# Optimization experiments

Hardware: AMD Instinct MI355X
Metric: run time of the kernel (lower is better)

## Reference

```python
"""Hybrid bidirectional encoder trunk: 4 interleaved layers (multi-scale pooling mixer / 2-D neighbourhood attention), each followed by a squared-ReLU MLP, pre-RMSNorm, plain residuals, final RMSNorm.
The same parameter arrays are applied to two request groups.
Inputs:  x_prompt (BATCH, SEQ, D_MODEL), x_sample (DEC_BATCH, DEC_SEQ, D_MODEL), weights.
Outputs: (y_prompt (BATCH, SEQ, D_MODEL), y_sample (DEC_BATCH, DEC_SEQ, D_MODEL)).
"""
import jax, jax.numpy as jnp
from jax import lax
import numpy as np

D_MODEL = 1024
BATCH = 32
SEQ = 2048
DEPTH = 4
DEC_BATCH = 16
DEC_SEQ = 4096

GRID_W = 64
N_MIXERS = 2
POOL_WINDOWS = (2, 4, 8, 16)
N_POOL_GROUPS = 4
POOL_GROUP = D_MODEL // N_POOL_GROUPS
N_HEADS = 16
HEAD_DIM = D_MODEL // N_HEADS
WIN_ROWS = 8
WIN_COLS = 16
Q_BLOCK_COLS = 16
K_BLOCK_COLS = Q_BLOCK_COLS + WIN_COLS
N_COL_BLOCKS = GRID_W // Q_BLOCK_COLS
D_FF = 4 * D_MODEL
RMS_EPS = 1e-6
NEG_INF = -1e30
N_POOL_LAYERS = (DEPTH + 1) // 2
N_ATTN_LAYERS = DEPTH // 2


def rms_norm(x, g):
    xf = x.astype(jnp.float32)
    y = xf * lax.rsqrt(jnp.mean(xf * xf, axis=-1, keepdims=True) + RMS_EPS)
    return (y * g.astype(jnp.float32)).astype(x.dtype)


def pool_mixer(h, w_groups, scale):
    b, s, _ = h.shape
    hg = h.reshape(b, s, N_POOL_GROUPS, POOL_GROUP).astype(jnp.float32)
    cs = jnp.concatenate([jnp.zeros((b, 1, N_POOL_GROUPS, POOL_GROUP), jnp.float32),
                          jnp.cumsum(hg, axis=1)], axis=1)
    t = jnp.arange(s)[:, None]
    w = jnp.array(POOL_WINDOWS, dtype=jnp.int32)[None, :]
    lo = jnp.clip(t - w // 2, 0, s - 1)
    hi = jnp.clip(t + w // 2 - 1, 0, s - 1)
    g_idx = jnp.arange(N_POOL_GROUPS)[None, :]
    window_sum = cs[:, hi + 1, g_idx, :] - cs[:, lo, g_idx, :]
    count = (hi - lo + 1).astype(jnp.float32)[None, :, :, None]
    pooled = (window_sum / count - hg).astype(h.dtype)
    mixed = jnp.einsum('bsgc,gcd->bsgd', pooled, w_groups)
    return mixed.reshape(b, s, D_MODEL) * scale


def _column_structure():
    qc = np.arange(GRID_W).reshape(N_COL_BLOCKS, Q_BLOCK_COLS)
    kb_start = np.clip(np.arange(N_COL_BLOCKS) * Q_BLOCK_COLS - WIN_COLS // 2, 0, GRID_W - K_BLOCK_COLS)
    kc = kb_start[:, None] + np.arange(K_BLOCK_COLS)[None, :]
    win_start = np.clip(qc - WIN_COLS // 2, 0, GRID_W - WIN_COLS)
    col_valid = (kc[:, None, :] >= win_start[:, :, None]) & (kc[:, None, :] < win_start[:, :, None] + WIN_COLS)
    dc_idx = np.clip(kc[:, None, :] - qc[:, :, None] + WIN_COLS - 1, 0, 2 * WIN_COLS - 2)
    return kc, col_valid, dc_idx


def neighborhood_attention(h, w_qkv, w_o, rpb):
    b, s, _ = h.shape
    rows = s // GRID_W
    kr = min(WIN_ROWS, rows)
    qkv = h @ w_qkv
    q, k, v = jnp.split(qkv, 3, axis=-1)
    q = q.reshape(b, rows, GRID_W, N_HEADS, HEAD_DIM) * (HEAD_DIM ** -0.5)
    k = k.reshape(b, rows, GRID_W, N_HEADS, HEAD_DIM)
    v = v.reshape(b, rows, GRID_W, N_HEADS, HEAD_DIM)
    kc_np, col_valid_np, dc_idx_np = _column_structure()
    kc = jnp.asarray(kc_np)
    col_valid = jnp.asarray(col_valid_np)[:, :, None, :]
    dc_idx = jnp.asarray(dc_idx_np)[:, :, None, :]

    def row_block(args):
        r, q_row = args
        r0 = jnp.clip(r - kr // 2, 0, rows - kr)
        k_rows = lax.dynamic_slice_in_dim(k, r0, kr, axis=1)
        v_rows = lax.dynamic_slice_in_dim(v, r0, kr, axis=1)
        k_blk = k_rows[:, :, kc]
        v_blk = v_rows[:, :, kc]
        qb = q_row.reshape(b, N_COL_BLOCKS, Q_BLOCK_COLS, N_HEADS, HEAD_DIM)
        sc = jnp.einsum('bjqhd,brjchd->bhjqrc', qb, k_blk,
                        preferred_element_type=jnp.float32)
        dr_idx = (r0 + jnp.arange(kr) - r + WIN_ROWS - 1)[None, None, :, None]
        bias = rpb[:, dr_idx, dc_idx]
        sc = jnp.where(col_valid, sc + bias[None].astype(jnp.float32), NEG_INF)
        p = jax.nn.softmax(sc, axis=(-2, -1)).astype(v.dtype)
        o = jnp.einsum('bhjqrc,brjchd->bjqhd', p, v_blk)
        return o.reshape(b, GRID_W, D_MODEL)

    out = lax.map(row_block, (jnp.arange(rows), jnp.moveaxis(q, 1, 0)))
    out = jnp.moveaxis(out, 0, 1).reshape(b, s, D_MODEL)
    return out @ w_o


def trunk(x, norm_mix, pool_w, pool_scale, w_qkv, rpb, w_o, norm_mlp, w_up, w_down, norm_final):
    for i in range(DEPTH):
        h = rms_norm(x, norm_mix[i])
        j = i // N_MIXERS
        if i % N_MIXERS == 0:
            x = x + pool_mixer(h, pool_w[j], pool_scale[j])
        else:
            x = x + neighborhood_attention(h, w_qkv[j], w_o[j], rpb[j])
        h = rms_norm(x, norm_mlp[i])
        x = x + jnp.square(jax.nn.relu(h @ w_up[i])) @ w_down[i]
    return rms_norm(x, norm_final)


def setup_inputs(seed: int = 0) -> dict:
    key = jax.random.key(seed)
    ks = jax.random.split(key, 12)
    f32 = jnp.float32
    return {
        "x_prompt": jax.random.normal(ks[0], (BATCH, SEQ, D_MODEL), f32),
        "x_sample": jax.random.normal(ks[1], (DEC_BATCH, DEC_SEQ, D_MODEL), f32),
        "norm_mix": 1.0 + 0.02 * jax.random.normal(ks[2], (DEPTH, D_MODEL), f32),
        "pool_w": jax.random.normal(ks[3], (N_POOL_LAYERS, N_POOL_GROUPS, POOL_GROUP, POOL_GROUP), f32) * POOL_GROUP ** -0.5,
        "pool_scale": 1.0 + 0.02 * jax.random.normal(ks[4], (N_POOL_LAYERS, D_MODEL), f32),
        "w_qkv": jax.random.normal(ks[5], (N_ATTN_LAYERS, D_MODEL, 3 * D_MODEL), f32) * D_MODEL ** -0.5,
        "rpb": 0.1 * jax.random.normal(ks[6], (N_ATTN_LAYERS, N_HEADS, 2 * WIN_ROWS - 1, 2 * WIN_COLS - 1), f32),
        "w_o": jax.random.normal(ks[7], (N_ATTN_LAYERS, D_MODEL, D_MODEL), f32) * D_MODEL ** -0.5,
        "norm_mlp": 1.0 + 0.02 * jax.random.normal(ks[8], (DEPTH, D_MODEL), f32),
        "w_up": jax.random.normal(ks[9], (DEPTH, D_MODEL, D_FF), f32) * D_MODEL ** -0.5,
        "w_down": jax.random.normal(ks[10], (DEPTH, D_FF, D_MODEL), f32) * D_FF ** -0.5,
        "norm_final": 1.0 + 0.02 * jax.random.normal(ks[11], (D_MODEL,), f32),
    }


def reference(x_prompt, x_sample, norm_mix, pool_w, pool_scale, w_qkv, rpb, w_o, norm_mlp, w_up, w_down, norm_final):
    y_prompt = trunk(x_prompt, norm_mix, pool_w, pool_scale, w_qkv, rpb, w_o, norm_mlp, w_up, w_down, norm_final)
    y_sample = trunk(x_sample, norm_mix, pool_w, pool_scale, w_qkv, rpb, w_o, norm_mlp, w_up, w_down, norm_final)
    return (y_prompt, y_sample)
```

## Files before the change

kernel.hip:

```cpp
#include <hip/hip_runtime.h>
#include <hip/hip_cooperative_groups.h>
#include <cstdio>
#include <cstdint>
namespace cg = cooperative_groups;
namespace pg8 {
#define PG8_LAS __attribute__((address_space(3)))
typedef unsigned short bf16_t;
typedef short bf16x8 __attribute__((ext_vector_type(8)));
typedef float f32x4 __attribute__((ext_vector_type(4)));
typedef unsigned u32x4 __attribute__((ext_vector_type(4)));
constexpr int BM = 256, BK = 64, HALF = 128, HTB = HALF * BK * 2  , STAGE_BYTES = 8 * HTB, NXCD = 8, WGM = 8;

__host__ __device__ __forceinline__ int lds_byte(int r, int c) { const int st = (r >> 4) * 2 + (c >> 5), rr = r & 15, cc = c & 31, ob = rr * 64 + cc * 2; return st * 1024 + (ob ^ (((ob >> 9) & 1) << 5)); }
__host__ __device__ __forceinline__ void stage_rc(int b, int& R, int& C) { const int st = b / 1024, sb = b % 1024, swz = sb ^ (((sb >> 9) & 1) << 5); R = (st >> 1) * 16 + swz / 64; C = (st & 1) * 32 + (swz % 64) / 2; }
__host__ __device__ __forceinline__ int perm32(int rho) { const int n = rho >> 4, i = rho & 15; return 8 * (i >> 2) + 4 * n + (i & 3); }

struct Unit { int pm, pn; };
struct Gemm { const bf16_t* A; const bf16_t* Bt; int M, N, K; size_t a_pn_stride; };

struct StaticOrder {
    int nM, nN, nwg, G, c;
    __host__ __device__ void init(int M, int N, int G_, int c_) { nM = M / BM; nN = N / BM; nwg = nM * nN; G = G_; c = c_; }
    __host__ __device__ bool next(int i, Unit& u) const {
        const long L = (long)i * G + c; if (L >= nwg) return false;
        int wgid = (int)L; { const int q = nwg / NXCD, r = nwg % NXCD, xcd = wgid % NXCD, off = wgid / NXCD; wgid = (xcd < r ? xcd * (q + 1) : r * (q + 1) + (xcd - r) * q) + off; }
        const int nig = WGM * nN, gid = wgid / nig, fm = gid * WGM, gsz = (nM - fm) < WGM ? (nM - fm) : WGM;
        u.pm = fm + ((wgid % nig) % gsz); u.pn = (wgid % nig) / gsz; return true;
    }
    __device__ __forceinline__ void a_ready(const Unit&) const {}
    __device__ __forceinline__ void done(const Unit&) const {}
};

__device__ __forceinline__ unsigned cvt_pk_bf16(float lo, float hi) { unsigned r; asm volatile("v_cvt_pk_bf16_f32 %0, %1, %2" : "=v"(r) : "v"(lo), "v"(hi)); return r; }
typedef float f32x2 __attribute__((ext_vector_type(2)));
template <int ACT, bool RS> struct EpiBf16 {
    static constexpr bool PERM = true, AFTER_DRAIN = false;
    bf16_t* O; int ldc; int split_cols; size_t split_stride; float scale0; const float* st;
    __device__ __forceinline__ void operator()(const f32x4 (&acc)[2][2][4][2], const Unit& u, int wr, int wc, int fr, int fq) const {
        const int row0 = u.pm * BM + wr * 64 + fr; int colt = u.pn * BM; bf16_t* base = O;
        float sc = 1.f; bool kplane = false;
        if (split_cols) { const int t = colt / split_cols; base += (size_t)t * split_stride; colt -= t * split_cols; if (t == 0) sc = scale0; kplane = (t == 1); }
        const size_t kprows = split_stride / 1024;
        const int col0 = colt + wc * 32 + 8 * fq;
        f32x4 pv[2][4];
        if (RS) {
#pragma unroll
            for (int ai = 0; ai < 2; ++ai)
#pragma unroll
                for (int m = 0; m < 4; ++m) pv[ai][m] = *(const f32x4*)(st + (size_t)(row0 + ai * HALF + m * 16) * 16 + 4 * fq);
            __builtin_amdgcn_sched_barrier(0);
        }
#pragma unroll
        for (int ai = 0; ai < 2; ++ai)
#pragma unroll
            for (int m = 0; m < 4; ++m) { const int row = row0 + ai * HALF + m * 16; bf16_t* rowp = base + (size_t)row * ldc + col0;
                float f = sc;
                if (RS) { float ss = (pv[ai][m][0] + pv[ai][m][1]) + (pv[ai][m][2] + pv[ai][m][3]); ss += __shfl_xor(ss, 16); ss += __shfl_xor(ss, 32);
                    const float r = __builtin_amdgcn_rsqf(ss * (1.0f / 1024.0f) + 1e-6f); f *= (ACT == 2) ? r * r : r; }
#pragma unroll
                for (int bj = 0; bj < 2; ++bj) { f32x4 v0 = acc[ai][bj][m][0], v1 = acc[ai][bj][m][1];
                    if (ACT == 2) {
#pragma unroll
                        for (int e = 0; e < 4; ++e) { const float a = fmaxf(v0[e], 0.f), b = fmaxf(v1[e], 0.f); v0[e] = a * a; v1[e] = b * b; } }
                    v0 = v0 * f; v1 = v1 * f; u32x4 w; w.x = cvt_pk_bf16(v0[0], v0[1]); w.y = cvt_pk_bf16(v0[2], v0[3]); w.z = cvt_pk_bf16(v1[0], v1[1]); w.w = cvt_pk_bf16(v1[2], v1[3]);
                    if (kplane) *(u32x4*)(base + ((size_t)(((colt >> 6) + 2 * bj + (wc >> 1)) * 8 + (wc & 1) * 4 + fq) * kprows + row) * 8) = w;
                    else *(u32x4*)(rowp + bj * HALF) = w; } }
    }
};
struct EpiRes {
    static constexpr bool PERM = true, AFTER_DRAIN = false;
    const float* base; float* out; bf16_t* xn; float* st; int ldc; const float* rs;
    __device__ __forceinline__ void operator()(const f32x4 (&acc)[2][2][4][2], const Unit& u, int wr, int wc, int fr, int fq) const {
        const int col0 = u.pn * BM + wc * 32 + 8 * fq;
#pragma unroll
        for (int ai = 0; ai < 2; ++ai) {
            f32x4 rp[4];
            if (rs) {
#pragma unroll
                for (int m = 0; m < 4; ++m) rp[m] = *(const f32x4*)(rs + (size_t)(u.pm * BM + ai * HALF + wr * 64 + m * 16 + fr) * 16 + 4 * fq);
            }
            f32x4 bs[4][2][2];
#pragma unroll
            for (int m = 0; m < 4; ++m) { const size_t off = (size_t)(u.pm * BM + ai * HALF + wr * 64 + m * 16 + fr) * ldc + col0;
#pragma unroll
                for (int bj = 0; bj < 2; ++bj) { bs[m][bj][0] = *(const f32x4*)(base + off + bj * HALF); bs[m][bj][1] = *(const f32x4*)(base + off + bj * HALF + 4); } }
            __builtin_amdgcn_sched_barrier(0);
#pragma unroll
            for (int m = 0; m < 4; ++m) { const int row = u.pm * BM + ai * HALF + wr * 64 + m * 16 + fr; const size_t off = (size_t)row * ldc + col0; float ss = 0.f;
                float f = 1.f;
                if (rs) { float q = (rp[m][0] + rp[m][1]) + (rp[m][2] + rp[m][3]); q += __shfl_xor(q, 16); q += __shfl_xor(q, 32); const float r = __builtin_amdgcn_rsqf(q * (1.0f / 1024.0f) + 1e-6f); f = r * r; }
#pragma unroll
                for (int bj = 0; bj < 2; ++bj) {
                    const f32x4 o0 = bs[m][bj][0] + acc[ai][bj][m][0] * f, o1 = bs[m][bj][1] + acc[ai][bj][m][1] * f;
                    *(f32x4*)(out + off + bj * HALF) = o0; *(f32x4*)(out + off + bj * HALF + 4) = o1;
                    if (xn) { u32x4 w; w.x = cvt_pk_bf16(o0[0], o0[1]); w.y = cvt_pk_bf16(o0[2], o0[3]); w.z = cvt_pk_bf16(o1[0], o1[1]); w.w = cvt_pk_bf16(o1[2], o1[3]);
                        *(u32x4*)(xn + off + bj * HALF) = w;
                        ss += (o0[0] * o0[0] + o0[1] * o0[1]) + (o0[2] * o0[2] + o0[3] * o0[3]) + (o1[0] * o1[0] + o1[1] * o1[1]) + (o1[2] * o1[2] + o1[3] * o1[3]); } }
                if (xn) { ss += __shfl_xor(ss, 16); ss += __shfl_xor(ss, 32); if (fq == 0) st[(size_t)row * 16 + u.pn * 4 + wc] = ss; } }
            __builtin_amdgcn_sched_barrier(0);
        }
    }
};
template <class Epi, class Sched, bool ALIGN_EPI = false, bool SP2 = false>
__device__ __forceinline__ void gemm_phase(PG8_LAS unsigned char* lds, const Gemm g, const Sched& S, const Epi& E, const int tid_in) {
    const int tid = tid_in, wid = __builtin_amdgcn_readfirstlane(tid >> 6), lane = tid & 63, wr = wid >> 2, wc = wid & 3, fr = lane & 15, fq = lane >> 4;
    const int K = g.K, nt = K / BK;
    unsigned voffA[2], voffB[2];
#pragma unroll
    for (int i = 0; i < 2; ++i) { int R, C; stage_rc(tid * 16 + i * 8192, R, C); const int Rb = Epi::PERM ? ((R & ~31) + perm32(R & 31)) : R;
        voffA[i] = (unsigned)(R * K + C) * 2u; voffB[i] = (unsigned)(Rb * K + C) * 2u; }
    const size_t kstep = (size_t)(BK * 2);
    const size_t hstep = (size_t)HALF * K * 2;
    const size_t tstep = 2 * hstep;
    const unsigned ldsw = (unsigned)wid * 1024u;
    const int aoff = lds_byte(wr * 64 + fr, fq * 8), boff = lds_byte(wc * 32 + fr, fq * 8);
#define PG8_SA(b, h) (((b) * 2 + (h)) * HTB)
#define PG8_SB(b, h) ((4 + (b) * 2 + (h)) * HTB)
#define PG8_STAGE(bufoff, gbase, voff) do { _Pragma("unroll") for (int _i = 0; _i < 2; ++_i) \
        __builtin_amdgcn_global_load_lds((const unsigned*)((const char*)(gbase) + (voff)[_i]), (PG8_LAS unsigned*)(lds + (bufoff) + ldsw + _i * 8192), 16, 0, 0); } while (0)
#define PG8_LDA(dst, b, h) do { _Pragma("unroll") for (int m = 0; m < 4; ++m) _Pragma("unroll") for (int k = 0; k < 2; ++k) dst[m][k] = *(const PG8_LAS bf16x8*)(lds + PG8_SA(b, h) + aoff + m * 2048 + k * 1024); } while (0)
#define PG8_LDB(dst, b, h) do { _Pragma("unroll") for (int n = 0; n < 2; ++n) _Pragma("unroll") for (int k = 0; k < 2; ++k) dst[n][k] = *(const PG8_LAS bf16x8*)(lds + PG8_SB(b, h) + boff + n * 2048 + k * 1024); } while (0)
#define PG8_MMA(ai, bj, At, Bt) do { __builtin_amdgcn_s_setprio(1); _Pragma("unroll") for (int m = 0; m < 4; ++m) _Pragma("unroll") for (int n = 0; n < 2; ++n) _Pragma("unroll") for (int k = 0; k < 2; ++k) \
        acc[ai][bj][m][n] = __builtin_amdgcn_mfma_f32_16x16x32_bf16(Bt[n][k], At[m][k], acc[ai][bj][m][n], 0, 0, 0); __builtin_amdgcn_s_setprio(0); } while (0)
#define PG8_WAIT_V(n) asm volatile("s_waitcnt vmcnt(" #n ")" ::: "memory")
#define PG8_WAIT_L(n) asm volatile("s_waitcnt lgkmcnt(" #n ")" ::: "memory")
#define PG8_BAR __builtin_amdgcn_s_barrier()
#define PG8_SCHED __builtin_amdgcn_sched_barrier(0)
    Unit cur, nxt; int ui = 0;
    if (!S.next(0, cur)) return;
    f32x4 acc[2][2][4][2];
#pragma unroll
    for (int a = 0; a < 2; ++a)
#pragma unroll
        for (int b = 0; b < 2; ++b)
#pragma unroll
            for (int m = 0; m < 4; ++m)
#pragma unroll
                for (int n = 0; n < 2; ++n) acc[a][b][m][n] = (f32x4){0.f, 0.f, 0.f, 0.f};
    bf16x8 At[4][2], B0[2][2], B1[2][2];
    const char* cA = (const char*)g.A + (size_t)cur.pm * tstep + (size_t)cur.pn * g.a_pn_stride; const char* cB = (const char*)g.Bt + (size_t)cur.pn * tstep;
    S.a_ready(cur);
    if constexpr (SP2) {
        PG8_STAGE(PG8_SB(0, 0), cB, voffB); PG8_STAGE(PG8_SB(0, 1), cB + hstep, voffB); PG8_STAGE(PG8_SA(0, 0), cA, voffA); PG8_STAGE(PG8_SA(0, 1), cA + hstep, voffA);
        if (wr == 1) PG8_BAR;
        PG8_WAIT_V(2); PG8_BAR;
        PG8_STAGE(PG8_SB(1, 0), cB + kstep, voffB); PG8_STAGE(PG8_SA(1, 0), cA + kstep, voffA); PG8_STAGE(PG8_SB(1, 1), cB + hstep + kstep, voffB);
        PG8_WAIT_V(6); PG8_BAR;
    } else {
        PG8_STAGE(PG8_SB(0, 0), cB, voffB); PG8_STAGE(PG8_SA(0, 0), cA, voffA); PG8_STAGE(PG8_SB(0, 1), cB + hstep, voffB); PG8_STAGE(PG8_SA(0, 1), cA + hstep, voffA);
        if (wr == 1) PG8_BAR;
        PG8_WAIT_V(4); PG8_BAR;
        PG8_STAGE(PG8_SB(1, 0), cB + kstep, voffB); PG8_STAGE(PG8_SA(1, 0), cA + kstep, voffA); PG8_STAGE(PG8_SB(1, 1), cB + hstep + kstep, voffB);
        PG8_WAIT_V(6); PG8_BAR;
    }
    for (;;) {
        const bool has_next = S.next(ui + 1, nxt);
        const char* nA = has_next ? (const char*)g.A + (size_t)nxt.pm * tstep + (size_t)nxt.pn * g.a_pn_stride : cA; const char* nB = has_next ? (const char*)g.Bt + (size_t)nxt.pn * tstep : cB;
        for (int t = 0; t < nt; t += 2) {
            const bool last = (t == nt - 2);
            const char* a1 = cA + (size_t)(t + 1) * kstep;
            const char* a2 = last ? nA : cA + (size_t)(t + 2) * kstep; const char* b2 = last ? nB : cB + (size_t)(t + 2) * kstep;
            const char* a3 = a2 + kstep; const char* b3 = b2 + kstep;
            if (last && has_next) S.a_ready(nxt);
            if constexpr (SP2) {
            PG8_LDB(B0, 0, 0); PG8_LDB(B1, 0, 1); PG8_SCHED; PG8_LDA(At, 0, 0); PG8_STAGE(PG8_SA(1, 1), a1 + hstep, voffA);
            PG8_WAIT_V(8); PG8_WAIT_L(0); PG8_BAR; PG8_MMA(0, 0, At, B0); PG8_MMA(0, 1, At, B1); PG8_BAR; PG8_SCHED;
            PG8_LDA(At, 0, 1); PG8_STAGE(PG8_SB(0, 0), b2, voffB); PG8_STAGE(PG8_SB(0, 1), b2 + hstep, voffB); PG8_STAGE(PG8_SA(0, 0), a2, voffA);
            PG8_WAIT_V(8); PG8_WAIT_L(0); PG8_BAR; PG8_MMA(1, 0, At, B0); PG8_MMA(1, 1, At, B1); PG8_BAR; PG8_SCHED;
            PG8_LDB(B0, 1, 0); PG8_LDB(B1, 1, 1); PG8_SCHED; PG8_LDA(At, 1, 0); PG8_STAGE(PG8_SA(0, 1), a2 + hstep, voffA);
            PG8_WAIT_V(8); PG8_WAIT_L(0); PG8_BAR; PG8_MMA(0, 0, At, B0); PG8_MMA(0, 1, At, B1); PG8_BAR; PG8_SCHED;
            PG8_LDA(At, 1, 1); PG8_STAGE(PG8_SB(1, 0), b3, voffB); PG8_STAGE(PG8_SB(1, 1), b3 + hstep, voffB); PG8_STAGE(PG8_SA(1, 0), a3, voffA);
            PG8_WAIT_V(8); PG8_WAIT_L(0); PG8_BAR; PG8_MMA(1, 0, At, B0); PG8_MMA(1, 1, At, B1); PG8_BAR; PG8_SCHED;
            } else {
            PG8_LDB(B0, 0, 0); PG8_SCHED; PG8_LDA(At, 0, 0); PG8_STAGE(PG8_SA(1, 1), a1 + hstep, voffA);
            PG8_WAIT_L(8); PG8_BAR; PG8_WAIT_L(0); PG8_MMA(0, 0, At, B0); PG8_BAR; PG8_SCHED;
            PG8_LDB(B1, 0, 1); PG8_STAGE(PG8_SB(0, 0), b2, voffB);
            PG8_BAR; PG8_WAIT_L(0); PG8_MMA(0, 1, At, B1); PG8_BAR;
            PG8_LDA(At, 0, 1); PG8_STAGE(PG8_SA(0, 0), a2, voffA);
            PG8_BAR; PG8_WAIT_L(0); PG8_MMA(1, 0, At, B0); PG8_BAR; PG8_SCHED;
            PG8_STAGE(PG8_SB(0, 1), b2 + hstep, voffB);
            PG8_WAIT_V(6); PG8_BAR; PG8_MMA(1, 1, At, B1); PG8_BAR;
            PG8_LDB(B0, 1, 0); PG8_SCHED; PG8_LDA(At, 1, 0); PG8_STAGE(PG8_SA(0, 1), a2 + hstep, voffA);
            PG8_WAIT_L(8); PG8_BAR; PG8_WAIT_L(0); PG8_MMA(0, 0, At, B0); PG8_BAR; PG8_SCHED;
            PG8_LDB(B1, 1, 1); PG8_STAGE(PG8_SB(1, 0), b3, voffB);
            PG8_BAR; PG8_WAIT_L(0); PG8_MMA(0, 1, At, B1); PG8_BAR;
            PG8_LDA(At, 1, 1); PG8_STAGE(PG8_SA(1, 0), a3, voffA);
            PG8_BAR; PG8_WAIT_L(0); PG8_MMA(1, 0, At, B0); PG8_BAR; PG8_SCHED;
            PG8_STAGE(PG8_SB(1, 1), b3 + hstep, voffB);
            PG8_WAIT_V(6); PG8_BAR; PG8_MMA(1, 1, At, B1); PG8_BAR;
            }
        }
        if constexpr (ALIGN_EPI) { if (wr == 0) PG8_BAR; }
        if constexpr (!Epi::AFTER_DRAIN) { E(acc, cur, wr, wc, fr, fq); S.done(cur); }
        if (!has_next) break;
#pragma unroll
        for (int a = 0; a < 2; ++a)
#pragma unroll
            for (int b = 0; b < 2; ++b)
#pragma unroll
                for (int m = 0; m < 4; ++m)
#pragma unroll
                    for (int n = 0; n < 2; ++n) acc[a][b][m][n] = (f32x4){0.f, 0.f, 0.f, 0.f};
        cur = nxt; cA = nA; cB = nB; ++ui;
        if constexpr (ALIGN_EPI) { if (wr == 1) PG8_BAR; }
    }
    PG8_WAIT_V(0);
    if constexpr (!ALIGN_EPI) { if (wr == 0) PG8_BAR; }
    PG8_BAR;
    if constexpr (Epi::AFTER_DRAIN) { E.fused(acc, cur, wr, wc, fr, fq, lds, wid, lane); S.done(cur); }
#undef PG8_SA
#undef PG8_SB
#undef PG8_STAGE
#undef PG8_LDA
#undef PG8_LDB
#undef PG8_MMA
#undef PG8_WAIT_V
#undef PG8_WAIT_L
#undef PG8_BAR
#undef PG8_SCHED
}
}
#ifndef PG8_SP2
#define PG8_SP2 true
#endif
#ifndef PG8_ALIGN
#define PG8_ALIGN true
#endif

constexpr int NWAVES = 8;
constexpr int D = 1024, FF = 4096, NH = 16, HD = 64, DEPTH = 4;
constexpr int NTOK = 131072;
constexpr int GROUP_TOK = 65536;
#ifndef MK_CH
#define MK_CH 65536
#endif
constexpr int CH = MK_CH;
constexpr int NCHUNK = NTOK / CH;
constexpr float RMS_EPS = 1e-6f;
constexpr float LOG2E = 1.4426950408889634f;
static_assert(GROUP_TOK % CH == 0 && CH % 4096 == 0, "chunking");

constexpr size_t MiB = 1u << 20;
constexpr size_t WS_WPOOL = 2 * MiB;
constexpr size_t WS_WQKV = 4 * MiB;
constexpr size_t WS_WO = 16 * MiB;
constexpr size_t WS_WUP = 20 * MiB;
constexpr size_t WS_WDN = 52 * MiB;
constexpr size_t WS_XN = 96 * MiB;
constexpr size_t WS_PG = WS_XN + (size_t)CH * D * 2;
constexpr size_t WS_ACT = WS_PG + (size_t)CH * D * 2;
constexpr size_t WS_CTL = 0, CTL_ZERO_BYTES = 65536;
constexpr size_t WS_STAT = 86 * MiB;
static_assert(WS_STAT + 2 * (size_t)CH * 64 <= WS_XN, "stat arrays");
constexpr size_t WS_END = WS_ACT + (size_t)CH * FF * 2;
static_assert(WS_XN >= WS_WDN + 32 * MiB && WS_END <= 1024 * MiB, "d_ws map");

constexpr int RING_BYTES = 131072;
constexpr int BIAS_OFF = RING_BYTES;
constexpr int MISC_OFF = RING_BYTES + 4096;
constexpr int LDS_BYTES = 147456;

#define GAS __attribute__((address_space(1)))
#define LAS __attribute__((address_space(3)))
typedef unsigned short bf16;
typedef unsigned v4u __attribute__((ext_vector_type(4)));
// ... 295 lines not shown
#pragma unroll
                for (int i = 0; i < 4; ++i) { const float p = __builtin_amdgcn_exp2f(S[kr][ai][i] - mx); S[kr][ai][i] = p; sum += p; }
        sum += __shfl_xor(sum, 16); sum += __shfl_xor(sum, 32);
        bf16x8 pf[4][2];
#pragma unroll
        for (int u = 0; u < 4; ++u)
#pragma unroll
            for (int ai = 0; ai < 2; ++ai) { v4u pw; pw.x = cvtpk(S[2 * u][ai][0], S[2 * u][ai][1]); pw.y = cvtpk(S[2 * u][ai][2], S[2 * u][ai][3]); pw.z = cvtpk(S[2 * u + 1][ai][0], S[2 * u + 1][ai][1]); pw.w = cvtpk(S[2 * u + 1][ai][2], S[2 * u + 1][ai][3]);
                pf[u][ai] = __builtin_bit_cast(bf16x8, pw); }
        asm volatile("s_waitcnt vmcnt(0)" ::: "memory");
        __syncthreads();
        const int nloc = loc + nx; const bool has_next = nloc < per;
        const int r_cur = r, tb_cur = tb;
        if (has_next) { id = xc * per + nloc; r = id & (rows - 1); hp = (id >> rows_shift) & 7; tb = (id >> (rows_shift + 3)) * seq_len; r0 = min(max(r - 4, 0), rows - 8); ATT_PREFETCH(); }
        (void)r_cur; (void)tb_cur;
        f32x4 O[4];
#pragma unroll
        for (int c = 0; c < 4; ++c) O[c] = (f32x4){0.f, 0.f, 0.f, 0.f};
        const LAS unsigned char* vb[2][2][4];
#pragma unroll
        for (int ai = 0; ai < 2; ++ai)
#pragma unroll
            for (int t = 0; t < 2; ++t)
#pragma unroll
                for (int c = 0; c < 4; ++c) { const int rho = 8 * fq + 4 * t + q4, chn = 2 * (4 * hh + c) + (p4 >> 1);
                    vb[ai][t][c] = lds + (ai ? a1 : a0) * 32768 + 256 * rho + 16 * (chn ^ (((rho & 3) << 2) | ((rho >> 2) & 3))) + 8 * (p4 & 1); }
#pragma unroll
        for (int u = 0; u < 4; ++u) {
#pragma unroll
            for (int ai = 0; ai < 2; ++ai) {
#pragma unroll
                for (int c = 0; c < 4; ++c) {
                    const s16x4 v0 = vtr(vb[ai][0][c] + u * 8192), v1 = vtr(vb[ai][1][c] + u * 8192);
                    const bf16x8 vf = __builtin_shufflevector(v0, v1, 0, 1, 2, 3, 4, 5, 6, 7);
                    O[c] = __builtin_amdgcn_mfma_f32_16x16x32_bf16(vf, pf[u][ai], O[c], 0, 0, 0);
                }
            }
            __builtin_amdgcn_sched_barrier(0);
        }
        const float inv = 1.0f / sum;
#pragma unroll
        for (int c = 0; c < 4; ++c) { v2u w; w.x = cvtpk(O[c][0] * inv, O[c][1] * inv); w.y = cvtpk(O[c][2] * inv, O[c][3] * inv);
            *(GAS v2u*)(Qb + qoff + 16 * c + 4 * fq) = w; }
        if (has_next) ATT_BIAS_WRITE();
    }
    __syncthreads();
#undef ATT_PREFETCH
#undef ATT_BIAS_WRITE
}
enum { K_POOL = 1, K_GEMM_RES = 3, K_GEMM_QKV = 4, K_GEMM_UP = 5, K_ATTN = 6, K_FINAL = 7 };
enum { F_A_X = 1, F_A_IN = 2, F_AUX_X = 4, F_AUX_IN = 8 };
struct Ph { int kind, flags, N, K; const void* A; const void* B; void* C; const void* aux; float* st; float* rs; unsigned long long a_pn_stride, pad; };
constexpr int PPC = 19;
struct Args { Ptrs p; Ph tab[PPC]; };
__global__ void __launch_bounds__(NWAVES * 64, 2) fwd_megakernel(Args args) {
    extern __shared__ __attribute__((aligned(16))) unsigned char lds_raw[];
    cg::grid_group grid = cg::this_grid();
    LAS unsigned char* lds = (LAS unsigned char*)lds_raw;
    volatile LAS unsigned* MISC = (volatile LAS unsigned*)(lds + MISC_OFF);
    for (int u = threadIdx.x; u < 32; u += NWAVES * 64) MISC[u] = 0u;
    __syncthreads();
    const XcdBarrier bar = xcd_barrier_post((unsigned*)(args.p.ws + WS_CTL), MISC + 8);
    {
        const int tid = threadIdx.x, lane = tid & 63, wave = __builtin_amdgcn_readfirstlane(tid >> 6);
        const int G = gridDim.x, bx = blockIdx.x;
        const int vcu = (G % 8 == 0) ? (bx % 8) * (G / 8) + bx / 8 : bx;
        prologue(args.p, lds, vcu * NWAVES + wave, G * NWAVES, wave, lane);
    }
    grid.sync();

    for (int ph = 0; ph < NCHUNK * PPC; ++ph) {
        int tid = threadIdx.x; asm volatile("" : "+v"(tid));
        int G = gridDim.x, bx = blockIdx.x; asm volatile("" : "+s"(G), "+s"(bx));
        const int lane = tid & 63, wave = __builtin_amdgcn_readfirstlane(tid >> 6);
        const int vcu = (G % 8 == 0) ? (bx % 8) * (G / 8) + bx / 8 : bx;
        const int gw = vcu * NWAVES + wave, NGW = G * NWAVES;
        const int ck = ph / PPC, idx = ph - ck * PPC;
        const Ph d = args.tab[idx];
        const int tok0 = ck * CH, grp = tok0 / GROUP_TOK, seq_len = grp ? 4096 : 2048;
        const float* xin = args.p.x_in[grp] + (size_t)(tok0 - grp * GROUP_TOK) * D;
        float* X = args.p.out + (size_t)tok0 * D;
        const void* A = (d.flags & F_A_X) ? (const void*)X : (d.flags & F_A_IN) ? (const void*)xin : d.A;
        const void* aux = (d.flags & F_AUX_X) ? (const void*)X : (d.flags & F_AUX_IN) ? (const void*)xin : d.aux;
        switch (d.kind) {
        case K_POOL: { int tid2 = threadIdx.x; asm volatile("" : "+v"(tid2));
            pool_phase(lds, (const float*)A, (const float*)aux, (bf16*)d.C, seq_len, vcu, G, tid2, __builtin_amdgcn_readfirstlane(tid2 >> 6), tid2 & 63); } break;
        case K_GEMM_RES: { pg8::Gemm g{(const bf16*)A, (const bf16*)d.B, CH, d.N, d.K, (size_t)d.a_pn_stride}; pg8::StaticOrder S; S.init(CH, d.N, G, bx);
            pg8::EpiRes E{(const float*)aux, X, (bf16*)d.C, d.st, D, d.rs};
            pg8::gemm_phase<pg8::EpiRes, pg8::StaticOrder, PG8_ALIGN, PG8_SP2>(lds, g, S, E, tid); } break;
        case K_GEMM_QKV: { pg8::Gemm g{(const bf16*)A, (const bf16*)d.B, CH, d.N, d.K, 0}; pg8::StaticOrder S; S.init(CH, d.N, G, bx);
            pg8::EpiBf16<0, true> E{(bf16*)d.C, D, D, (size_t)CH * D, 0.125f * LOG2E, d.st};
            pg8::gemm_phase<pg8::EpiBf16<0, true>, pg8::StaticOrder, PG8_ALIGN, PG8_SP2>(lds, g, S, E, tid); } break;
        case K_GEMM_UP: { pg8::Gemm g{(const bf16*)A, (const bf16*)d.B, CH, d.N, d.K, 0}; pg8::StaticOrder S; S.init(CH, d.N, G, bx);
            pg8::EpiBf16<2, false> E{(bf16*)d.C, FF, 0, 0, 1.f, nullptr};
            pg8::gemm_phase<pg8::EpiBf16<2, false>, pg8::StaticOrder, PG8_ALIGN, PG8_SP2>(lds, g, S, E, tid); } break;
        case K_ATTN: attn_phase(lds, (bf16*)d.C, (const bf16*)d.C + (size_t)CH * D, (const bf16*)d.C + 2 * (size_t)CH * D, (const float*)aux, seq_len, G, bx, tid, wave, lane); break;
        default: norm_rows_f32_inplace(X, (const float*)aux, CH, gw, NGW, lane); break;
        }
        if (d.kind != K_FINAL) xcd_barrier(bar);
    }
}

extern "C" void kernel_launch(void* const* d_in, const int* in_sizes, int n_in, void* d_out, int out_size, void* d_ws, size_t ws_size, hipStream_t stream) {
    static int grid = 0;
    if (grid == 0) {
        if (n_in != 12 || in_sizes[0] != GROUP_TOK * D || in_sizes[1] != GROUP_TOK * D || out_size != NTOK * D || ws_size < WS_END) {
            fprintf(stderr, "kernel_launch: unexpected shapes (n_in %d, out %d, ws %zu < %zu); nothing launched\n", n_in, out_size, ws_size, (size_t)WS_END); grid = -1; return; }
        int dev = 0, cus = 0, per_cu = 0;
        if (hipGetDevice(&dev) != hipSuccess || hipDeviceGetAttribute(&cus, hipDeviceAttributeMultiprocessorCount, dev) != hipSuccess) { fprintf(stderr, "kernel_launch: device query failed\n"); grid = -1; return; }
        if (hipFuncSetAttribute((const void*)fwd_megakernel, hipFuncAttributeMaxDynamicSharedMemorySize, LDS_BYTES) != hipSuccess) { fprintf(stderr, "kernel_launch: hipFuncSetAttribute failed\n"); grid = -1; return; }
        if (hipOccupancyMaxActiveBlocksPerMultiprocessor(&per_cu, (const void*)fwd_megakernel, NWAVES * 64, LDS_BYTES) != hipSuccess || per_cu < 1) { fprintf(stderr, "kernel_launch: occupancy query gave %d\n", per_cu); per_cu = 1; }
        (void)hipGetLastError();
        grid = cus * per_cu;
    }
    if (grid < 0) return;
    if (hipMemsetAsync((char*)d_ws + WS_CTL, 0, CTL_ZERO_BYTES, stream) != hipSuccess) { fprintf(stderr, "kernel_launch: hipMemsetAsync failed\n"); return; }
    Args a{};
    Ptrs& p = a.p;
    p.x_in[0] = (const float*)d_in[0]; p.x_in[1] = (const float*)d_in[1]; p.norm_mix = (const float*)d_in[2]; p.pool_w = (const float*)d_in[3]; p.pool_scale = (const float*)d_in[4];
    p.w_qkv = (const float*)d_in[5]; p.rpb = (const float*)d_in[6]; p.w_o = (const float*)d_in[7]; p.norm_mlp = (const float*)d_in[8]; p.w_up = (const float*)d_in[9];
    p.w_down = (const float*)d_in[10]; p.norm_final = (const float*)d_in[11]; p.out = (float*)d_out; p.ws = (unsigned char*)d_ws;
    unsigned char* ws = (unsigned char*)d_ws;
    bf16* WPOOL = (bf16*)(ws + WS_WPOOL); bf16* WQKV = (bf16*)(ws + WS_WQKV); bf16* WO = (bf16*)(ws + WS_WO); bf16* WUP = (bf16*)(ws + WS_WUP); bf16* WDN = (bf16*)(ws + WS_WDN);
    bf16* XN = (bf16*)(ws + WS_XN); bf16* PG = (bf16*)(ws + WS_PG); bf16* QB = (bf16*)(ws + WS_ACT); bf16* HB = (bf16*)(ws + WS_ACT);
    float* SA = (float*)(ws + WS_STAT); float* SB = SA + (size_t)CH * 16;
    int n = 0;
    auto add = [&](int kind, int flags, int N, int K, const void* A, const void* B, void* C, const void* aux, float* st, float* rs, unsigned long long aps) {
        Ph& d = a.tab[n++]; d.kind = kind; d.flags = flags; d.N = N; d.K = K; d.A = A; d.B = B; d.C = C; d.aux = aux; d.st = st; d.rs = rs; d.a_pn_stride = aps; d.pad = 0; };
    for (int layer = 0; layer < DEPTH; ++layer) {
        const int j = layer >> 1;
        if ((layer & 1) == 0) {
            add(K_POOL, layer == 0 ? F_A_IN : F_A_X, 0, 0, nullptr, nullptr, PG, p.norm_mix + layer * D, nullptr, nullptr, 0);
            add(K_GEMM_RES, layer == 0 ? F_AUX_IN : F_AUX_X, D, 256, PG, WPOOL + (size_t)j * 1024 * 256, XN, nullptr, SA, nullptr, (unsigned long long)CH * 256 * 2);
        } else {
            add(K_GEMM_QKV, 0, 3 * D, D, XN, WQKV + (size_t)j * 3 * D * D, QB, nullptr, SB, nullptr, 0);
            add(K_ATTN, 0, 0, 0, nullptr, nullptr, QB, p.rpb + (size_t)j * NH * 15 * 31, nullptr, nullptr, 0);
            add(K_GEMM_RES, F_AUX_X, D, D, QB, WO + (size_t)j * D * D, XN, nullptr, SA, nullptr, 0);
        }
        add(K_GEMM_UP, 0, FF, D, XN, WUP + (size_t)layer * D * FF, HB, nullptr, SA, nullptr, 0);
        add(K_GEMM_RES, F_AUX_X, D, FF, HB, WDN + (size_t)layer * D * FF, (layer & 1) == 0 ? XN : nullptr, nullptr, SB, SA, 0);
    }
    add(K_FINAL, 0, 0, 0, nullptr, nullptr, nullptr, p.norm_final, nullptr, nullptr, 0);
    if (n != PPC) { fprintf(stderr, "kernel_launch: phase table has %d entries, expected %d\n", n, PPC); return; }
    void* kargs[] = {&a};
    hipError_t e = hipLaunchCooperativeKernel((const void*)fwd_megakernel, dim3(grid), dim3(NWAVES * 64), kargs, LDS_BYTES, stream);
    if (e != hipSuccess) fprintf(stderr, "kernel_launch: cooperative launch failed: %s (grid %d)\n", hipGetErrorString(e), grid);
}
```

Baseline: 13.23 ms.

## Store GEMM activation operands pre-tiled in LDS-staging layout for contiguous A loads

The residual epilogue now writes its normalized bf16 copy (xn), and the up-projection epilogue writes its squared-ReLU output, in a tiled format. Each 128x64 block is laid out exactly as the swizzled LDS stage expects and occupies one contiguous 16 KB chunk. The QKV, up and down GEMMs read A with per-thread offsets into that chunk and 16 KB k-steps instead of row-strided addresses, so global loads become fully contiguous. This is meant to cut TLB and row-stride overhead on A fetches. The phase dispatch switch is also rewritten as an if-chain over a scalar-forced kind value, which adds complexity and couples producer and consumer layouts.

```diff
diff --git a/kernel.hip b/kernel.hip
--- a/kernel.hip
+++ b/kernel.hip
@@ -16,7 +16,7 @@
 __host__ __device__ __forceinline__ int perm32(int rho) { const int n = rho >> 4, i = rho & 15; return 8 * (i >> 2) + 4 * n + (i & 3); }
 
 struct Unit { int pm, pn; };
-struct Gemm { const bf16_t* A; const bf16_t* Bt; int M, N, K; size_t a_pn_stride; };
+struct Gemm { const bf16_t* A; const bf16_t* Bt; int M, N, K; size_t a_pn_stride; int a_tiled; };
 
 struct StaticOrder {
     int nM, nN, nwg, G, c;
@@ -35,7 +35,7 @@
 typedef float f32x2 __attribute__((ext_vector_type(2)));
 template <int ACT, bool RS> struct EpiBf16 {
     static constexpr bool PERM = true, AFTER_DRAIN = false;
-    bf16_t* O; int ldc; int split_cols; size_t split_stride; float scale0; const float* st;
+    bf16_t* O; int ldc; int split_cols; size_t split_stride; float scale0; const float* st; int tiled;
     __device__ __forceinline__ void operator()(const f32x4 (&acc)[2][2][4][2], const Unit& u, int wr, int wc, int fr, int fq) const {
         const int row0 = u.pm * BM + wr * 64 + fr; int colt = u.pn * BM; bf16_t* base = O;
         float sc = 1.f; bool kplane = false;
@@ -64,6 +64,8 @@
                         for (int e = 0; e < 4; ++e) { const float a = fmaxf(v0[e], 0.f), b = fmaxf(v1[e], 0.f); v0[e] = a * a; v1[e] = b * b; } }
                     v0 = v0 * f; v1 = v1 * f; u32x4 w; w.x = cvt_pk_bf16(v0[0], v0[1]); w.y = cvt_pk_bf16(v0[2], v0[3]); w.z = cvt_pk_bf16(v1[0], v1[1]); w.w = cvt_pk_bf16(v1[2], v1[3]);
                     if (kplane) *(u32x4*)(base + ((size_t)(((colt >> 6) + 2 * bj + (wc >> 1)) * 8 + (wc & 1) * 4 + fq) * kprows + row) * 8) = w;
+                    else if (tiled) { const int r_ = row & 255, c_ = col0 + bj * HALF;
+                        *(u32x4*)((char*)base + ((size_t)(((row >> 8) * 2 + (r_ >> 7)) * (ldc >> 6) + (c_ >> 6)) << 14) + lds_byte(r_ & 127, c_ & 63)) = w; }
                     else *(u32x4*)(rowp + bj * HALF) = w; } }
     }
 };
@@ -94,7 +96,8 @@
                     const f32x4 o0 = bs[m][bj][0] + acc[ai][bj][m][0] * f, o1 = bs[m][bj][1] + acc[ai][bj][m][1] * f;
                     *(f32x4*)(out + off + bj * HALF) = o0; *(f32x4*)(out + off + bj * HALF + 4) = o1;
                     if (xn) { u32x4 w; w.x = cvt_pk_bf16(o0[0], o0[1]); w.y = cvt_pk_bf16(o0[2], o0[3]); w.z = cvt_pk_bf16(o1[0], o1[1]); w.w = cvt_pk_bf16(o1[2], o1[3]);
-                        *(u32x4*)(xn + off + bj * HALF) = w;
+                        { const int c_ = col0 + bj * HALF;
+                          *(u32x4*)((char*)xn + ((size_t)((u.pm * 2 + ai) * (ldc >> 6) + (c_ >> 6)) << 14) + lds_byte(wr * 64 + m * 16 + fr, c_ & 63)) = w; }
                         ss += (o0[0] * o0[0] + o0[1] * o0[1]) + (o0[2] * o0[2] + o0[3] * o0[3]) + (o1[0] * o1[0] + o1[1] * o1[1]) + (o1[2] * o1[2] + o1[3] * o1[3]); } }
                 if (xn) { ss += __shfl_xor(ss, 16); ss += __shfl_xor(ss, 32); if (fq == 0) st[(size_t)row * 16 + u.pn * 4 + wc] = ss; } }
             __builtin_amdgcn_sched_barrier(0);
@@ -108,10 +111,11 @@
     unsigned voffA[2], voffB[2];
 #pragma unroll
     for (int i = 0; i < 2; ++i) { int R, C; stage_rc(tid * 16 + i * 8192, R, C); const int Rb = Epi::PERM ? ((R & ~31) + perm32(R & 31)) : R;
-        voffA[i] = (unsigned)(R * K + C) * 2u; voffB[i] = (unsigned)(Rb * K + C) * 2u; }
+        voffA[i] = g.a_tiled ? (unsigned)(tid * 16 + i * 8192) : (unsigned)(R * K + C) * 2u; voffB[i] = (unsigned)(Rb * K + C) * 2u; }
     const size_t kstep = (size_t)(BK * 2);
     const size_t hstep = (size_t)HALF * K * 2;
     const size_t tstep = 2 * hstep;
+    const size_t kstepA = g.a_tiled ? (size_t)16384 : kstep, hstepA = g.a_tiled ? (size_t)nt * 16384 : hstep, tstepA = 2 * hstepA;
     const unsigned ldsw = (unsigned)wid * 1024u;
     const int aoff = lds_byte(wr * 64 + fr, fq * 8), boff = lds_byte(wc * 32 + fr, fq * 8);
 #define PG8_SA(b, h) (((b) * 2 + (h)) * HTB)
@@ -138,41 +142,41 @@
 #pragma unroll
                 for (int n = 0; n < 2; ++n) acc[a][b][m][n] = (f32x4){0.f, 0.f, 0.f, 0.f};
     bf16x8 At[4][2], B0[2][2], B1[2][2];
-    const char* cA = (const char*)g.A + (size_t)cur.pm * tstep + (size_t)cur.pn * g.a_pn_stride; const char* cB = (const char*)g.Bt + (size_t)cur.pn * tstep;
+    const char* cA = (const char*)g.A + (size_t)cur.pm * tstepA + (size_t)cur.pn * g.a_pn_stride; const char* cB = (const char*)g.Bt + (size_t)cur.pn * tstep;
     S.a_ready(cur);
     if constexpr (SP2) {
-        PG8_STAGE(PG8_SB(0, 0), cB, voffB); PG8_STAGE(PG8_SB(0, 1), cB + hstep, voffB); PG8_STAGE(PG8_SA(0, 0), cA, voffA); PG8_STAGE(PG8_SA(0, 1), cA + hstep, voffA);
+        PG8_STAGE(PG8_SB(0, 0), cB, voffB); PG8_STAGE(PG8_SB(0, 1), cB + hstep, voffB); PG8_STAGE(PG8_SA(0, 0), cA, voffA); PG8_STAGE(PG8_SA(0, 1), cA + hstepA, voffA);
         if (wr == 1) PG8_BAR;
         PG8_WAIT_V(2); PG8_BAR;
-        PG8_STAGE(PG8_SB(1, 0), cB + kstep, voffB); PG8_STAGE(PG8_SA(1, 0), cA + kstep, voffA); PG8_STAGE(PG8_SB(1, 1), cB + hstep + kstep, voffB);
+        PG8_STAGE(PG8_SB(1, 0), cB + kstep, voffB); PG8_STAGE(PG8_SA(1, 0), cA + kstepA, voffA); PG8_STAGE(PG8_SB(1, 1), cB + hstep + kstep, voffB);
         PG8_WAIT_V(6); PG8_BAR;
     } else {
-        PG8_STAGE(PG8_SB(0, 0), cB, voffB); PG8_STAGE(PG8_SA(0, 0), cA, voffA); PG8_STAGE(PG8_SB(0, 1), cB + hstep, voffB); PG8_STAGE(PG8_SA(0, 1), cA + hstep, voffA);
+        PG8_STAGE(PG8_SB(0, 0), cB, voffB); PG8_STAGE(PG8_SA(0, 0), cA, voffA); PG8_STAGE(PG8_SB(0, 1), cB + hstep, voffB); PG8_STAGE(PG8_SA(0, 1), cA + hstepA, voffA);
         if (wr == 1) PG8_BAR;
         PG8_WAIT_V(4); PG8_BAR;
-        PG8_STAGE(PG8_SB(1, 0), cB + kstep, voffB); PG8_STAGE(PG8_SA(1, 0), cA + kstep, voffA); PG8_STAGE(PG8_SB(1, 1), cB + hstep + kstep, voffB);
+        PG8_STAGE(PG8_SB(1, 0), cB + kstep, voffB); PG8_STAGE(PG8_SA(1, 0), cA + kstepA, voffA); PG8_STAGE(PG8_SB(1, 1), cB + hstep + kstep, voffB);
         PG8_WAIT_V(6); PG8_BAR;
     }
     for (;;) {
         const bool has_next = S.next(ui + 1, nxt);
-        const char* nA = has_next ? (const char*)g.A + (size_t)nxt.pm * tstep + (size_t)nxt.pn * g.a_pn_stride : cA; const char* nB = has_next ? (const char*)g.Bt + (size_t)nxt.pn * tstep : cB;
+        const char* nA = has_next ? (const char*)g.A + (size_t)nxt.pm * tstepA + (size_t)nxt.pn * g.a_pn_stride : cA; const char* nB = has_next ? (const char*)g.Bt + (size_t)nxt.pn * tstep : cB;
         for (int t = 0; t < nt; t += 2) {
             const bool last = (t == nt - 2);
-            const char* a1 = cA + (size_t)(t + 1) * kstep;
-            const char* a2 = last ? nA : cA + (size_t)(t + 2) * kstep; const char* b2 = last ? nB : cB + (size_t)(t + 2) * kstep;
-            const char* a3 = a2 + kstep; const char* b3 = b2 + kstep;
+            const char* a1 = cA + (size_t)(t + 1) * kstepA;
+            const char* a2 = last ? nA : cA + (size_t)(t + 2) * kstepA; const char* b2 = last ? nB : cB + (size_t)(t + 2) * kstep;
+            const char* a3 = a2 + kstepA; const char* b3 = b2 + kstep;
             if (last && has_next) S.a_ready(nxt);
             if constexpr (SP2) {
-            PG8_LDB(B0, 0, 0); PG8_LDB(B1, 0, 1); PG8_SCHED; PG8_LDA(At, 0, 0); PG8_STAGE(PG8_SA(1, 1), a1 + hstep, voffA);
+            PG8_LDB(B0, 0, 0); PG8_LDB(B1, 0, 1); PG8_SCHED; PG8_LDA(At, 0, 0); PG8_STAGE(PG8_SA(1, 1), a1 + hstepA, voffA);
             PG8_WAIT_V(8); PG8_WAIT_L(0); PG8_BAR; PG8_MMA(0, 0, At, B0); PG8_MMA(0, 1, At, B1); PG8_BAR; PG8_SCHED;
             PG8_LDA(At, 0, 1); PG8_STAGE(PG8_SB(0, 0), b2, voffB); PG8_STAGE(PG8_SB(0, 1), b2 + hstep, voffB); PG8_STAGE(PG8_SA(0, 0), a2, voffA);
             PG8_WAIT_V(8); PG8_WAIT_L(0); PG8_BAR; PG8_MMA(1, 0, At, B0); PG8_MMA(1, 1, At, B1); PG8_BAR; PG8_SCHED;
-            PG8_LDB(B0, 1, 0); PG8_LDB(B1, 1, 1); PG8_SCHED; PG8_LDA(At, 1, 0); PG8_STAGE(PG8_SA(0, 1), a2 + hstep, voffA);
+            PG8_LDB(B0, 1, 0); PG8_LDB(B1, 1, 1); PG8_SCHED; PG8_LDA(At, 1, 0); PG8_STAGE(PG8_SA(0, 1), a2 + hstepA, voffA);
             PG8_WAIT_V(8); PG8_WAIT_L(0); PG8_BAR; PG8_MMA(0, 0, At, B0); PG8_MMA(0, 1, At, B1); PG8_BAR; PG8_SCHED;
             PG8_LDA(At, 1, 1); PG8_STAGE(PG8_SB(1, 0), b3, voffB); PG8_STAGE(PG8_SB(1, 1), b3 + hstep, voffB); PG8_STAGE(PG8_SA(1, 0), a3, voffA);
             PG8_WAIT_V(8); PG8_WAIT_L(0); PG8_BAR; PG8_MMA(1, 0, At, B0); PG8_MMA(1, 1, At, B1); PG8_BAR; PG8_SCHED;
             } else {
-            PG8_LDB(B0, 0, 0); PG8_SCHED; PG8_LDA(At, 0, 0); PG8_STAGE(PG8_SA(1, 1), a1 + hstep, voffA);
+            PG8_LDB(B0, 0, 0); PG8_SCHED; PG8_LDA(At, 0, 0); PG8_STAGE(PG8_SA(1, 1), a1 + hstepA, voffA);
             PG8_WAIT_L(8); PG8_BAR; PG8_WAIT_L(0); PG8_MMA(0, 0, At, B0); PG8_BAR; PG8_SCHED;
             PG8_LDB(B1, 0, 1); PG8_STAGE(PG8_SB(0, 0), b2, voffB);
             PG8_BAR; PG8_WAIT_L(0); PG8_MMA(0, 1, At, B1); PG8_BAR;
@@ -180,7 +184,7 @@
             PG8_BAR; PG8_WAIT_L(0); PG8_MMA(1, 0, At, B0); PG8_BAR; PG8_SCHED;
             PG8_STAGE(PG8_SB(0, 1), b2 + hstep, voffB);
             PG8_WAIT_V(6); PG8_BAR; PG8_MMA(1, 1, At, B1); PG8_BAR;
-            PG8_LDB(B0, 1, 0); PG8_SCHED; PG8_LDA(At, 1, 0); PG8_STAGE(PG8_SA(0, 1), a2 + hstep, voffA);
+            PG8_LDB(B0, 1, 0); PG8_SCHED; PG8_LDA(At, 1, 0); PG8_STAGE(PG8_SA(0, 1), a2 + hstepA, voffA);
             PG8_WAIT_L(8); PG8_BAR; PG8_WAIT_L(0); PG8_MMA(0, 0, At, B0); PG8_BAR; PG8_SCHED;
             PG8_LDB(B1, 1, 1); PG8_STAGE(PG8_SB(1, 0), b3, voffB);
             PG8_BAR; PG8_WAIT_L(0); PG8_MMA(0, 1, At, B1); PG8_BAR;
@@ -642,21 +646,22 @@
         float* X = args.p.out + (size_t)tok0 * D;
         const void* A = (d.flags & F_A_X) ? (const void*)X : (d.flags & F_A_IN) ? (const void*)xin : d.A;
         const void* aux = (d.flags & F_AUX_X) ? (const void*)X : (d.flags & F_AUX_IN) ? (const void*)xin : d.aux;
-        switch (d.kind) {
-        case K_POOL: { int tid2 = threadIdx.x; asm volatile("" : "+v"(tid2));
-            pool_phase(lds, (const float*)A, (const float*)aux, (bf16*)d.C, seq_len, vcu, G, tid2, __builtin_amdgcn_readfirstlane(tid2 >> 6), tid2 & 63); } break;
-        case K_GEMM_RES: { pg8::Gemm g{(const bf16*)A, (const bf16*)d.B, CH, d.N, d.K, (size_t)d.a_pn_stride}; pg8::StaticOrder S; S.init(CH, d.N, G, bx);
+#define KIND_IS(x) ([&]() { int kd_ = d.kind; asm volatile("" : "+s"(kd_)); return kd_ == (x); }())
+        if (0) {}
+        else if (KIND_IS(K_POOL)) { { int tid2 = threadIdx.x; asm volatile("" : "+v"(tid2));
+            pool_phase(lds, (const float*)A, (const float*)aux, (bf16*)d.C, seq_len, vcu, G, tid2, __builtin_amdgcn_readfirstlane(tid2 >> 6), tid2 & 63); } }
+        else if (KIND_IS(K_GEMM_RES)) { pg8::Gemm g{(const bf16*)A, (const bf16*)d.B, CH, d.N, d.K, (size_t)d.a_pn_stride, d.K == FF  }; pg8::StaticOrder S; S.init(CH, d.N, G, bx);
             pg8::EpiRes E{(const float*)aux, X, (bf16*)d.C, d.st, D, d.rs};
-            pg8::gemm_phase<pg8::EpiRes, pg8::StaticOrder, PG8_ALIGN, PG8_SP2>(lds, g, S, E, tid); } break;
-        case K_GEMM_QKV: { pg8::Gemm g{(const bf16*)A, (const bf16*)d.B, CH, d.N, d.K, 0}; pg8::StaticOrder S; S.init(CH, d.N, G, bx);
-            pg8::EpiBf16<0, true> E{(bf16*)d.C, D, D, (size_t)CH * D, 0.125f * LOG2E, d.st};
-            pg8::gemm_phase<pg8::EpiBf16<0, true>, pg8::StaticOrder, PG8_ALIGN, PG8_SP2>(lds, g, S, E, tid); } break;
-        case K_GEMM_UP: { pg8::Gemm g{(const bf16*)A, (const bf16*)d.B, CH, d.N, d.K, 0}; pg8::StaticOrder S; S.init(CH, d.N, G, bx);
-            pg8::EpiBf16<2, false> E{(bf16*)d.C, FF, 0, 0, 1.f, nullptr};
-            pg8::gemm_phase<pg8::EpiBf16<2, false>, pg8::StaticOrder, PG8_ALIGN, PG8_SP2>(lds, g, S, E, tid); } break;
-        case K_ATTN: attn_phase(lds, (bf16*)d.C, (const bf16*)d.C + (size_t)CH * D, (const bf16*)d.C + 2 * (size_t)CH * D, (const float*)aux, seq_len, G, bx, tid, wave, lane); break;
-        default: norm_rows_f32_inplace(X, (const float*)aux, CH, gw, NGW, lane); break;
-        }
+            pg8::gemm_phase<pg8::EpiRes, pg8::StaticOrder, PG8_ALIGN, PG8_SP2>(lds, g, S, E, tid); }
+        else if (KIND_IS(K_GEMM_QKV)) { pg8::Gemm g{(const bf16*)A, (const bf16*)d.B, CH, d.N, d.K, 0, 1  }; pg8::StaticOrder S; S.init(CH, d.N, G, bx);
+            pg8::EpiBf16<0, true> E{(bf16*)d.C, D, D, (size_t)CH * D, 0.125f * LOG2E, d.st, 0};
+            pg8::gemm_phase<pg8::EpiBf16<0, true>, pg8::StaticOrder, PG8_ALIGN, PG8_SP2>(lds, g, S, E, tid); }
+        else if (KIND_IS(K_GEMM_UP)) { pg8::Gemm g{(const bf16*)A, (const bf16*)d.B, CH, d.N, d.K, 0, 1  }; pg8::StaticOrder S; S.init(CH, d.N, G, bx);
+            pg8::EpiBf16<2, false> E{(bf16*)d.C, FF, 0, 0, 1.f, nullptr, 1};
+            pg8::gemm_phase<pg8::EpiBf16<2, false>, pg8::StaticOrder, PG8_ALIGN, PG8_SP2>(lds, g, S, E, tid); }
+        else if (KIND_IS(K_ATTN)) { attn_phase(lds, (bf16*)d.C, (const bf16*)d.C + (size_t)CH * D, (const bf16*)d.C + 2 * (size_t)CH * D, (const float*)aux, seq_len, G, bx, tid, wave, lane); }
+        else { norm_rows_f32_inplace(X, (const float*)aux, CH, gw, NGW, lane); }
+#undef KIND_IS
         if (d.kind != K_FINAL) xcd_barrier(bar);
     }
 }
```

Result: no change. 12.98 ms (-1.9%).
